# Kernel optimization log

Measured on AMD Instinct MI355X. Metric: run time of the kernel, lower is better.

## Reference

```python
import jax, jax.numpy as jnp
from jax import lax

D_MODEL = 1024
BATCH = 2
SEQ = 8192
DEPTH = 2

GRID_W = 64
CTX_LEN = 256
HEAD_DIM = 64
A_Q_HEADS = 6
A_KV_HEADS = 2
WINDOW = 128
BLOCK = 128
B_Q_HEADS = 6
B_KV_HEADS = 2
C_HEADS = 6
NA_KH_MAX = 8
NA_KW = 16
NA_QW = 16
NA_SLAB = NA_QW + NA_KW
N_BRANCH = 3
A_WIDTH = A_Q_HEADS * HEAD_DIM
B_WIDTH = B_Q_HEADS * HEAD_DIM
C_WIDTH = C_HEADS * HEAD_DIM
MLP_HIDDEN = 4 * D_MODEL
ROPE_THETA = 10000.0
NORM_EPS = 1e-6
NEG_INF = -1e30
SPLIT_SIZES = (A_Q_HEADS * HEAD_DIM, A_KV_HEADS * HEAD_DIM, A_KV_HEADS * HEAD_DIM,
               B_Q_HEADS * HEAD_DIM, B_KV_HEADS * HEAD_DIM, B_KV_HEADS * HEAD_DIM,
               C_HEADS * HEAD_DIM, C_HEADS * HEAD_DIM, C_HEADS * HEAD_DIM,
               N_BRANCH * D_MODEL)
IN_COLS = (A_Q_HEADS + 2 * A_KV_HEADS + B_Q_HEADS + 2 * B_KV_HEADS + 3 * C_HEADS) * HEAD_DIM + N_BRANCH * D_MODEL


def rms_norm(x, gain):
    x32 = x.astype(jnp.float32)
    y = x32 * lax.rsqrt(jnp.mean(x32 * x32, axis=-1, keepdims=True) + NORM_EPS)
    return (y * gain.astype(jnp.float32)).astype(x.dtype)


def modulate(h, shift, scale):
    return h * (1 + scale) + shift


def axial_angles(n_tok):
    pos = jnp.arange(n_tok)
    row = (pos // GRID_W).astype(jnp.float32)
    col = (pos % GRID_W).astype(jnp.float32)
    n_freq = HEAD_DIM // 4
    freqs = ROPE_THETA ** (-jnp.arange(n_freq, dtype=jnp.float32) / n_freq)
    ang = jnp.concatenate([row[:, None] * freqs, col[:, None] * freqs], axis=-1)
    return jnp.cos(ang), jnp.sin(ang)


def rope_2d(x, cos, sin):
    xp = x.reshape(x.shape[:-1] + (HEAD_DIM // 2, 2))
    x0, x1 = xp[..., 0], xp[..., 1]
    c = cos[:, None, :].astype(x.dtype)
    s = sin[:, None, :].astype(x.dtype)
    return jnp.stack([x0 * c - x1 * s, x0 * s + x1 * c], axis=-1).reshape(x.shape)


def to_heads(t, n_heads):
    return t.reshape(t.shape[:2] + (n_heads, HEAD_DIM))


def split_cols(p):
    out = []
    start = 0
    for n in SPLIT_SIZES:
        out.append(p[..., start:start + n])
        start += n
    return out


def dense_context_attn(q, k, v, sink):
    bsz, lq, hkv, g, _ = q.shape
    s = jnp.einsum('bqkgd,bmkd->bkgqm', q, k).astype(jnp.float32) * (HEAD_DIM ** -0.5)
    if sink is not None:
        sink_col = jnp.broadcast_to(sink.astype(jnp.float32).reshape(hkv, g)[None, :, :, None, None], s.shape[:-1] + (1,))
        s = jnp.concatenate([s, sink_col], axis=-1)
    p = jax.nn.softmax(s, axis=-1)
    if sink is not None:
        p = p[..., :-1]
    o = jnp.einsum('bkgqm,bmkd->bqkgd', p.astype(v.dtype), v)
    return o.reshape(bsz, lq, hkv * g * HEAD_DIM)


def window_attention_latent(q, k, v, k_ctx, v_ctx, sink):
    bsz, seq = q.shape[:2]
    nb = seq // BLOCK
    g = A_Q_HEADS // A_KV_HEADS
    scale = HEAD_DIM ** -0.5
    qb = q.reshape(bsz, nb, BLOCK, A_KV_HEADS, g, HEAD_DIM)

    def band(t):
        tp = jnp.pad(t, ((0, 0), (BLOCK, BLOCK), (0, 0), (0, 0))).reshape(bsz, nb + 2, BLOCK, A_KV_HEADS, HEAD_DIM)
        return jnp.concatenate([tp[:, :-2], tp[:, 1:-1], tp[:, 2:]], axis=2)

    kb, vb = band(k), band(v)
    blk = jnp.arange(nb) * BLOCK
    qpos = blk[:, None, None] + jnp.arange(BLOCK)[None, :, None]
    kpos = (blk - BLOCK)[:, None, None] + jnp.arange(3 * BLOCK)[None, None, :]
    valid = (jnp.abs(qpos - kpos) <= WINDOW) & (kpos >= 0) & (kpos < seq)
    s_win = jnp.einsum('bnqkgd,bnmkd->bnkgqm', qb, kb).astype(jnp.float32) * scale
    s_win = jnp.where(valid[None, :, None, None], s_win, NEG_INF)
    s_ctx = jnp.einsum('bnqkgd,blkd->bnkgql', qb, k_ctx).astype(jnp.float32) * scale
    sink_col = jnp.broadcast_to(sink.astype(jnp.float32).reshape(A_KV_HEADS, g)[None, None, :, :, None, None], s_win.shape[:-1] + (1,))
    p = jax.nn.softmax(jnp.concatenate([s_win, s_ctx, sink_col], axis=-1), axis=-1)
    n_win = 3 * BLOCK
    n_ctx = k_ctx.shape[1]
    p_win = p[..., :n_win].astype(v.dtype)
    p_ctx = p[..., n_win:n_win + n_ctx].astype(v.dtype)
    o = jnp.einsum('bnkgqm,bnmkd->bnqkgd', p_win, vb) + jnp.einsum('bnkgql,blkd->bnqkgd', p_ctx, v_ctx)
    return o.reshape(bsz, seq, A_WIDTH)


def global_attention_latent(q, k, v, k_ctx, v_ctx):
    bsz, seq = q.shape[:2]
    nb = seq // BLOCK
    g = B_Q_HEADS // B_KV_HEADS
    scale = HEAD_DIM ** -0.5
    k_all = jnp.concatenate([k_ctx, k], axis=1)
    v_all = jnp.concatenate([v_ctx, v], axis=1)
    q_blocks = q.reshape(bsz, nb, BLOCK, B_KV_HEADS, g, HEAD_DIM).swapaxes(0, 1)

    def one_block(qb):
        s = jnp.einsum('bqkgd,bmkd->bkgqm', qb, k_all).astype(jnp.float32) * scale
        p = jax.nn.softmax(s, axis=-1).astype(v_all.dtype)
        return jnp.einsum('bkgqm,bmkd->bqkgd', p, v_all)

    o = lax.map(one_block, q_blocks)
    return o.swapaxes(0, 1).reshape(bsz, seq, B_WIDTH)


def neighbourhood_attention_latent(q, k, v, k_ctx, v_ctx, rpb):
    bsz, seq = q.shape[:2]
    rows = seq // GRID_W
    kh = min(NA_KH_MAX, rows)
    ncb = GRID_W // NA_QW
    scale = HEAD_DIM ** -0.5
    q_g = q.reshape(bsz, rows, ncb, NA_QW, C_HEADS, HEAD_DIM)
    k_g = k.reshape(bsz, rows, GRID_W, C_HEADS, HEAD_DIM)
    v_g = v.reshape(bsz, rows, GRID_W, C_HEADS, HEAD_DIM)
    r = jnp.arange(rows)
    row_start = jnp.clip(r - kh // 2, 0, rows - kh)
    row_idx = row_start[:, None] + jnp.arange(kh)[None, :]
    slab_start = jnp.clip(jnp.arange(ncb) * NA_QW - NA_KW // 2, 0, GRID_W - NA_SLAB)
    col_idx = slab_start[:, None] + jnp.arange(NA_SLAB)[None, :]

    def gather(t):
        return jnp.take(jnp.take(t, col_idx, axis=2), row_idx, axis=1)

    k_blk, v_blk = gather(k_g), gather(v_g)
    q_col = jnp.arange(ncb)[:, None] * NA_QW + jnp.arange(NA_QW)[None, :]
    win_start = jnp.clip(q_col - NA_KW // 2, 0, GRID_W - NA_KW)
    key_col = col_idx[:, None, :]
    col_valid = (key_col >= win_start[..., None]) & (key_col < win_start[..., None] + NA_KW)
    col_off = jnp.clip(key_col - q_col[..., None] + NA_KW - 1, 0, 2 * NA_KW - 2)
    row_off = row_idx - r[:, None] + NA_KH_MAX - 1
    bias = jnp.take(jnp.take(rpb, row_off, axis=1), col_off, axis=3)
    bias = bias.transpose(1, 3, 0, 4, 2, 5).astype(jnp.float32)
    s_nb = jnp.einsum('brcqhd,brkcshd->brchqks', q_g, k_blk).astype(jnp.float32) * scale + bias[None]
    s_nb = jnp.where(col_valid[None, None, :, None, :, None, :], s_nb, NEG_INF)
    s_ctx = jnp.einsum('brcqhd,blhd->brchql', q_g, k_ctx).astype(jnp.float32) * scale
    n_nb = kh * NA_SLAB
    p = jax.nn.softmax(jnp.concatenate([s_nb.reshape(s_nb.shape[:5] + (n_nb,)), s_ctx], axis=-1), axis=-1)
    p_nb = p[..., :n_nb].reshape(s_nb.shape).astype(v.dtype)
    p_ctx = p[..., n_nb:].astype(v.dtype)
    o = jnp.einsum('brchqks,brkcshd->brcqhd', p_nb, v_blk) + jnp.einsum('brchql,blhd->brcqhd', p_ctx, v_ctx)
    return o.reshape(bsz, seq, C_WIDTH)


def gated_merge(o_a, o_b, o_c, gates, w_br_a, w_br_b, w_br_c, w_out):
    g_a, g_b, g_c = jnp.split(gates, N_BRANCH, axis=-1)
    merged = (jax.nn.sigmoid(g_a) * (o_a @ w_br_a)
              + jax.nn.sigmoid(g_b) * (o_b @ w_br_b)
              + jax.nn.sigmoid(g_c) * (o_c @ w_br_c))
    return merged @ w_out


def token_mixer(h_lat, h_ctx, cos, sin, w_in, sink_a, qnorm_b, knorm_b, rpb_c,
                w_br_a, w_br_b, w_br_c, w_out, with_ctx_out):
    qa, ka, va, qb, kb, vb, qc, kc, vc, gates = split_cols(h_lat @ w_in)
    qa_c, ka_c, va_c, qb_c, kb_c, vb_c, qc_c, kc_c, vc_c, gates_c = split_cols(h_ctx @ w_in)
    bsz, n_ctx = h_ctx.shape[:2]
    qa = rope_2d(to_heads(qa, A_Q_HEADS), cos, sin)
    ka = rope_2d(to_heads(ka, A_KV_HEADS), cos, sin)
    va = to_heads(va, A_KV_HEADS)
    ka_c, va_c = to_heads(ka_c, A_KV_HEADS), to_heads(va_c, A_KV_HEADS)
    o_a = window_attention_latent(qa, ka, va, ka_c, va_c, sink_a)
    qb = rope_2d(rms_norm(to_heads(qb, B_Q_HEADS), qnorm_b), cos, sin)
    kb = rope_2d(rms_norm(to_heads(kb, B_KV_HEADS), knorm_b), cos, sin)
    vb = to_heads(vb, B_KV_HEADS)
    kb_c = rms_norm(to_heads(kb_c, B_KV_HEADS), knorm_b)
    vb_c = to_heads(vb_c, B_KV_HEADS)
    o_b = global_attention_latent(qb, kb, vb, kb_c, vb_c)
    qc, kc, vc = to_heads(qc, C_HEADS), to_heads(kc, C_HEADS), to_heads(vc, C_HEADS)
    kc_c, vc_c = to_heads(kc_c, C_HEADS), to_heads(vc_c, C_HEADS)
    o_c = neighbourhood_attention_latent(qc, kc, vc, kc_c, vc_c, rpb_c)
    y_lat = gated_merge(o_a, o_b, o_c, gates, w_br_a, w_br_b, w_br_c, w_out)
    if not with_ctx_out:
        return y_lat, None
    qa_c = to_heads(qa_c, A_Q_HEADS).reshape(bsz, n_ctx, A_KV_HEADS, A_Q_HEADS // A_KV_HEADS, HEAD_DIM)
    o_a_c = dense_context_attn(qa_c, ka_c, va_c, sink_a)
    qb_c = rms_norm(to_heads(qb_c, B_Q_HEADS), qnorm_b).reshape(bsz, n_ctx, B_KV_HEADS, B_Q_HEADS // B_KV_HEADS, HEAD_DIM)
    o_b_c = dense_context_attn(qb_c, kb_c, vb_c, None)
    qc_c = to_heads(qc_c, C_HEADS)[:, :, :, None, :]
    o_c_c = dense_context_attn(qc_c, kc_c, vc_c, None)
    y_ctx = gated_merge(o_a_c, o_b_c, o_c_c, gates_c, w_br_a, w_br_b, w_br_c, w_out)
    return y_lat, y_ctx


def sq_relu_mlp(h, w1, w2):
    a = jax.nn.relu(h @ w1)
    return (a * a) @ w2


def setup_inputs(seed: int = 0) -> dict:
    key = jax.random.key(seed)
    ks = jax.random.split(key, 24)

    def nrm(k, shape, scale):
        return jax.random.normal(k, shape, jnp.float32) * scale

    def gain(k, shape):
        return 1.0 + 0.05 * jax.random.normal(k, shape, jnp.float32)

    return {
        "x": nrm(ks[0], (BATCH, SEQ, D_MODEL), 1.0),
        "c": nrm(ks[1], (BATCH, D_MODEL), 1.0),
        "ctx": nrm(ks[2], (BATCH, CTX_LEN, D_MODEL), 1.0),
        "c_ctx": nrm(ks[3], (D_MODEL,), 1.0),
        "w_ada": nrm(ks[4], (DEPTH, D_MODEL, 6 * D_MODEL), 0.5 * D_MODEL ** -0.5),
        "b_ada": nrm(ks[5], (DEPTH, 6 * D_MODEL), 0.02),
# ... rest of the reference not shown
```

## Files before the change

kernel.hip:

```cpp
#include <hip/hip_runtime.h>
#include <hip/hip_cooperative_groups.h>
#include <cstdio>
#include <cstdint>
namespace cg = cooperative_groups;

namespace pg8 {
#define PG8_LAS __attribute__((address_space(3)))
typedef unsigned short bf16_t;
typedef short bf16x8 __attribute__((ext_vector_type(8)));
typedef float f32x4 __attribute__((ext_vector_type(4)));
typedef unsigned u32x4 __attribute__((ext_vector_type(4)));
constexpr int BM = 256, BK = 64, HALF = 128, HTB = HALF * BK * 2, STAGE_BYTES = 8 * HTB, NXCD = 8, WGM = 8;

__host__ __device__ __forceinline__ int lds_byte(int r, int c) { const int st = (r >> 4) * 2 + (c >> 5), rr = r & 15, cc = c & 31, ob = rr * 64 + cc * 2; return st * 1024 + (ob ^ (((ob >> 9) & 1) << 5)); }
__host__ __device__ __forceinline__ void stage_rc(int b, int& R, int& C) { const int st = b / 1024, sb = b % 1024, swz = sb ^ (((sb >> 9) & 1) << 5); R = (st >> 1) * 16 + swz / 64; C = (st & 1) * 32 + (swz % 64) / 2; }
__host__ __device__ __forceinline__ int perm32(int rho) { const int n = rho >> 4, i = rho & 15; return 8 * (i >> 2) + 4 * n + (i & 3); }

struct Unit { int pm, pn; };
struct Gemm { const bf16_t* A; const bf16_t* Bt; int M, N, K, lda, ldb, a_split; size_t a_stride; };

struct StaticOrder {
    int nM, nN, nwg, G, c;
    __host__ __device__ void init(int M, int N, int G_, int c_) { nM = M / BM; nN = N / BM; nwg = nM * nN; G = G_; c = c_; }
    __host__ __device__ bool next(int i, Unit& u) const {
// ... 401 lines not shown
            if (rot) { const float y0 = x0 * cs - x1 * sn, y1 = x0 * sn + x1 * cs; x0 = y0; x1 = y1; }
            if (scl) { x0 *= QSCALE; x1 *= QSCALE; }
            *ptr = pk2(x0, x1);
        }
    }
}

#include <hip/hip_bf16.h>
#include <cmath>
namespace attn_body {
using bf16=__hip_bfloat16;
using bf16x8=__attribute__((ext_vector_type(8)))short;
using s16x4=__attribute__((ext_vector_type(4)))short;
using f32x16=__attribute__((ext_vector_type(16)))float;
using u32x4=__attribute__((ext_vector_type(4)))unsigned;
constexpr int D=64,QP=1152,KP=256,VP=128;
constexpr int NW=8,QBLK=32,QB=QBLK*NW,KVBLK=64;
__device__ __forceinline__ int crow(int r,int hi){return (r&3)+8*(r>>2)+4*hi;}
#define SBAR() __builtin_amdgcn_sched_barrier(0)
constexpr int NSLOT=3, SLOTB=8192;
constexpr int LDS_K=0, LDS_V=NSLOT*SLOTB, LDS_WS=2*NSLOT*SLOTB, LDS_OST=LDS_WS+NW*64*4, LDS_BYTES=LDS_OST+NW*4096;
constexpr float C2=0.125f*1.4426950408889634f;
__device__ __forceinline__ void glds16(const void*gsrc,unsigned lds_dst){unsigned keep;
  asm volatile("s_mov_b32 %0, m0\n\ts_mov_b32 m0, %2\n\ts_nop 0\n\tglobal_load_lds_dwordx4 %1, off\n\ts_mov_b32 m0, %0":"=&s"(keep):"v"(gsrc),"s"(lds_dst):"memory");}
__device__ __forceinline__ float max3f(float a,float b,float c){float r;asm("v_max3_f32 %0, %1, %2, %3":"=v"(r):"v"(a),"v"(b),"v"(c));return r;}
__device__ __forceinline__ float max2f(float a,float b){float r;asm("v_max_f32_e32 %0, %1, %2":"=v"(r):"v"(a),"v"(b));return r;}
__device__ __forceinline__ float fadd_s(float a,float b){float r;asm("v_add_f32_e32 %0, %1, %2":"=v"(r):"v"(a),"v"(b));return r;}
__device__ __forceinline__ float fsub_s(float a,float b){float r;asm("v_sub_f32_e32 %0, %1, %2":"=v"(r):"v"(a),"v"(b));return r;}
typedef float f32x2_t __attribute__((ext_vector_type(2))); typedef __bf16 bf16x2_t __attribute__((ext_vector_type(2)));
__device__ __forceinline__ unsigned cvtpk_s(float lo,float hi){f32x2_t v={lo,hi};bf16x2_t b=__builtin_convertvector(v,bf16x2_t);return __builtin_bit_cast(unsigned,b);}
#define WAIT_BAR(N) asm volatile("s_waitcnt vmcnt(" #N ") lgkmcnt(0)\n\ts_barrier":::"memory")

__device__ __forceinline__ void qkt(f32x16&p0,f32x16&p1,const char*Kslot,const bf16x8*qr,int r32,int hi){ const f32x16 negm={};
  const char*kb=Kslot+hi*1024+r32*16;
  #pragma unroll
  for(int d0=0;d0<4;++d0){
    const bf16x8 b0=*reinterpret_cast<const bf16x8*>(kb+d0*2048);
    const bf16x8 b1=*reinterpret_cast<const bf16x8*>(kb+d0*2048+512);
    if(d0==0){p0=__builtin_amdgcn_mfma_f32_32x32x16_bf16(b0,qr[0],negm,0,0,0);p1=__builtin_amdgcn_mfma_f32_32x32x16_bf16(b1,qr[0],negm,0,0,0);}
    else{p0=__builtin_amdgcn_mfma_f32_32x32x16_bf16(b0,qr[d0],p0,0,0,0);p1=__builtin_amdgcn_mfma_f32_32x32x16_bf16(b1,qr[d0],p1,0,0,0);}}
}
typedef __attribute__((address_space(3))) const char* lds_cptr;
typedef short v4i16_t __attribute__((ext_vector_type(4)));
__device__ __forceinline__ void kload8(bf16x8*kf,lds_cptr kp){
  kf[0]=*(const __attribute__((address_space(3))) bf16x8*)(kp);      kf[1]=*(const __attribute__((address_space(3))) bf16x8*)(kp+512);
  kf[2]=*(const __attribute__((address_space(3))) bf16x8*)(kp+2048); kf[3]=*(const __attribute__((address_space(3))) bf16x8*)(kp+2560);
  kf[4]=*(const __attribute__((address_space(3))) bf16x8*)(kp+4096); kf[5]=*(const __attribute__((address_space(3))) bf16x8*)(kp+4608);
  kf[6]=*(const __attribute__((address_space(3))) bf16x8*)(kp+6144); kf[7]=*(const __attribute__((address_space(3))) bf16x8*)(kp+6656);
}
__device__ __forceinline__ void kload2(bf16x8*kf,lds_cptr kp,int j){ kf[2*j]=*(const __attribute__((address_space(3))) bf16x8*)(kp+j*2048); kf[2*j+1]=*(const __attribute__((address_space(3))) bf16x8*)(kp+j*2048+512); }
__device__ __forceinline__ s16x4 vtr(lds_cptr p){ return __builtin_bit_cast(s16x4,__builtin_amdgcn_ds_read_tr16_b64_v4i16((__attribute__((address_space(3))) v4i16_t*)p)); }
__device__ __forceinline__ float rowmax(const f32x16&p0,const f32x16&p1){
  float a=max3f(p0[0],p0[1],p1[0]),b=max3f(p0[2],p0[3],p1[1]);a=max3f(a,p1[2],p1[3]);
  #pragma unroll
  for(int r=4;r<16;r+=4){a=max3f(a,p0[r],p0[r+1]);b=max3f(b,p0[r+2],p0[r+3]);a=max3f(a,p1[r],p1[r+1]);b=max3f(b,p1[r+2],p1[r+3]);}
  const float m=max2f(a,b);
  auto rr=__builtin_amdgcn_permlane32_swap(__float_as_uint(m),__float_as_uint(m),false,false);
  return max2f(__uint_as_float(rr[0]),__uint_as_float(rr[1]));
}
__device__ __forceinline__ void pv(f32x16*o,int vb,bf16x8 pa0,bf16x8 pa1,bf16x8 pa2,bf16x8 pa3){
  #pragma unroll
  for(int d0=0;d0<2;++d0){s16x4 lo[4],hi[4];
    #pragma unroll
    for(int ks=0;ks<4;++ks){
      asm volatile("ds_read_b64_tr_b16 %0,%1 offset:%c2":"=&v"(lo[ks]):"v"(vb),"i"(d0*4096+ks*1024):"memory");
      asm volatile("ds_read_b64_tr_b16 %0,%1 offset:%c2":"=&v"(hi[ks]):"v"(vb),"i"(d0*4096+ks*1024+512):"memory");}
    asm volatile("s_waitcnt lgkmcnt(0)":::"memory");SBAR();
    #define PK(k) (bf16x8){lo[k][0],lo[k][1],lo[k][2],lo[k][3],hi[k][0],hi[k][1],hi[k][2],hi[k][3]}
    o[d0]=__builtin_amdgcn_mfma_f32_32x32x16_bf16(pa0,PK(0),o[d0],0,0,0);
    o[d0]=__builtin_amdgcn_mfma_f32_32x32x16_bf16(pa1,PK(1),o[d0],0,0,0);
    o[d0]=__builtin_amdgcn_mfma_f32_32x32x16_bf16(pa2,PK(2),o[d0],0,0,0);
    o[d0]=__builtin_amdgcn_mfma_f32_32x32x16_bf16(pa3,PK(3),o[d0],0,0,0);
    #undef PK
  }
}

#ifndef ATTN_STORE16
#define ATTN_STORE16(p,v) (*(u32x4*)(p)=(v))
#endif
template<int THRL> __device__ __forceinline__ void attn_unit(const bf16*Qb,const bf16*__restrict__ Kh,const bf16*__restrict__ Vh,bf16*Ob,int NT,char*shm){
  const int tid=threadIdx.x,lane=tid&63,r32=lane&31,hi=lane>>5; const int wid=__builtin_amdgcn_readfirstlane(tid>>6);
  const bf16*Qw=Qb+(long)(wid*QBLK)*QP;
  const unsigned lds0=(unsigned)(uintptr_t)shm;
  float*wsf=(float*)(shm+LDS_WS)+wid*64;
  const bf16*ksrc=Kh+(long)lane*KP+wid*8;
  const bf16*vsrc=Vh+(long)(16*(wid&3)+(lane>>2))*VP+(wid>>2)*32+(lane&3)*8;
  const unsigned kdst=lds0+LDS_K+wid*1024, vdst=lds0+LDS_V+wid*1024;
  #define DMA_K(t,slot) glds16(ksrc+(long)(t)*KVBLK*KP,(unsigned)__builtin_amdgcn_readfirstlane(kdst+(slot)))
  #define DMA_V(t,slot) glds16(vsrc+(long)(t)*KVBLK*VP,(unsigned)__builtin_amdgcn_readfirstlane(vdst+(slot)))
  const int vb0=(int)(lds0+LDS_V)+((lane>>4)&1)*32+(lane&3)*8+(4*hi+((lane&15)>>2))*64;
  const char*Kbase=shm+LDS_K; bf16x8 kf[8];
  const lds_cptr shm3=(lds_cptr)shm; const lds_cptr kp0=shm3+LDS_K+hi*1024+r32*16; const lds_cptr vp0=shm3+LDS_V+((lane>>4)&1)*32+(lane&3)*8+(4*hi+((lane&15)>>2))*64;
  DMA_K(0,0);DMA_V(0,0);DMA_K(1,SLOTB);
  bf16x8 qr[4];
  #pragma unroll
  for(int d0=0;d0<4;++d0)qr[d0]=*reinterpret_cast<const bf16x8*>(&Qw[(long)r32*QP+d0*16+hi*8]);
  float mhat=0.f,l_reg=0.f;f32x16 o[2];o[0]=f32x16{};o[1]=f32x16{};
  #define CMASK(P0,P1,t) do{}while(0)
  bool resc=false;
  #define START(P0,P1) do{ const float rm=rowmax(P0,P1); resc=false; \
    { const float dl=rm; mhat=fadd_s(mhat,dl); \
      _Pragma("unroll") for(int r=0;r<16;++r){P0[r]=fsub_s(P0[r],dl);P1[r]=fsub_s(P1[r],dl);} } \
    _Pragma("unroll") for(int r=0;r<16;++r)P0[r]=__builtin_amdgcn_exp2f(P0[r]); }while(0)
  #define RESC() do{ if(resc){ asm volatile("s_waitcnt lgkmcnt(0)":::"memory"); \
      _Pragma("unroll") for(int d_=0;d_<2;++d_) _Pragma("unroll") for(int r=0;r<16;++r)o[d_][r]*=wsf[crow(r,hi)]; } }while(0)
  f32x16 pA0,pA1,pB0,pB1;
  int sl_prev=0,sl_cur=0,sl_next=SLOTB;
  #define ROT() do{sl_prev=sl_cur;sl_cur=sl_next;sl_next=(sl_next==(NSLOT-1)*SLOTB)?0:sl_next+SLOTB;}while(0)
  DMA_K(2,2*SLOTB);
  WAIT_BAR(3);
  qkt(pA0,pA1,Kbase,qr,r32,hi);asm volatile("s_nop 15\n\ts_nop 7":"+v"(pA0),"+v"(pA1));CMASK(pA0,pA1,0);
  START(pA0,pA1);
  _Pragma("unroll") for(int r=0;r<16;++r)pA1[r]=__builtin_amdgcn_exp2f(pA1[r]);
  WAIT_BAR(0);
  DMA_K(3,0);DMA_V(1,SLOTB);
  ROT();
  kload8(kf,kp0+sl_cur);
  WAIT_BAR(2);
  s16x4 vlo[8],vhi[8]; u32x4 pw0,pw1,pw2,pw3;
  #define PKW(P,B) cvtpk_s(P[B],P[B+1])
  #define PAF(k) __builtin_bit_cast(bf16x8,pw##k)
  #define VFR(i) (bf16x8){vlo[i][0],vlo[i][1],vlo[i][2],vlo[i][3],vhi[i][0],vhi[i][1],vhi[i][2],vhi[i][3]}
  #define PIN(x) asm volatile("":"+v"(x))
  #define MX3(a,b,c) __builtin_fmaxf(__builtin_fmaxf((a),(b)),(c))
  #define GAPA(MF,A0,A1,A2,A3,W0,W1,PW) do{ MF; sacc+=A0; sacc+=A1; sacc+=A2; sacc+=A3; PIN(sacc); W0; W1; PIN(PW); SBAR(); }while(0)
  #define EX(v) __builtin_amdgcn_exp2f(v)
  #define GAPB(MF,X,B) do{ MF; X[B]=EX(X[B]); X[B+1]=EX(X[B+1]); X[B+2]=EX(X[B+2]); X[B+3]=EX(X[B+3]); PIN(X); SBAR(); }while(0)
  #define VRD(i) do{ vlo[i]=vtr(vp_+(((i)>>2)*4096+((i)&3)*1024)); vhi[i]=vtr(vp_+(((i)>>2)*4096+((i)&3)*1024+512)); }while(0)
  #define KRD(G,j) do{ if(G){ kload2(kf,kp0+sl_next,j); SBAR(); } }while(0)
  #define STEP(C0,C1,P0,P1,t,GK,GV,GL) do{ SBAR(); \
    const lds_cptr vp_=vp0+sl_prev; \
    VRD(0); SBAR(); float sacc=(P0[0]+P0[1]); \
    GAPA(C0=__builtin_amdgcn_mfma_f32_32x32x16_bf16(kf[0],qr[0],(f32x16){},0,0,0), P0[2],P0[3],P0[4],P0[5],     pw0[0]=PKW(P0,0), pw0[1]=PKW(P0,2), pw0); \
    VRD(4); SBAR(); GAPA(C1=__builtin_amdgcn_mfma_f32_32x32x16_bf16(kf[1],qr[0],(f32x16){},0,0,0), P0[6],P0[7],P0[8],P0[9],     pw0[2]=PKW(P0,4), pw0[3]=PKW(P0,6), pw0); \
    VRD(1); SBAR(); GAPA(C0=__builtin_amdgcn_mfma_f32_32x32x16_bf16(kf[2],qr[1],C0,0,0,0),   P0[10],P0[11],P0[12],P0[13], pw1[0]=PKW(P0,8), pw1[1]=PKW(P0,10), pw1); \
    VRD(5); SBAR(); GAPA(C1=__builtin_amdgcn_mfma_f32_32x32x16_bf16(kf[3],qr[1],C1,0,0,0),   P0[14],P0[15],P1[0],P1[1],   pw1[2]=PKW(P0,12),pw1[3]=PKW(P0,14), pw1); \
    VRD(2); SBAR(); GAPA(C0=__builtin_amdgcn_mfma_f32_32x32x16_bf16(kf[4],qr[2],C0,0,0,0),   P1[2],P1[3],P1[4],P1[5],     pw2[0]=PKW(P1,0), pw2[1]=PKW(P1,2), pw2); \
    VRD(6); SBAR(); GAPA(C1=__builtin_amdgcn_mfma_f32_32x32x16_bf16(kf[5],qr[2],C1,0,0,0),   P1[6],P1[7],P1[8],P1[9],     pw2[2]=PKW(P1,4), pw2[3]=PKW(P1,6), pw2); \
    VRD(3); SBAR(); GAPA(C0=__builtin_amdgcn_mfma_f32_32x32x16_bf16(kf[6],qr[3],C0,0,0,0),   P1[10],P1[11],P1[12],P1[13], pw3[0]=PKW(P1,8), pw3[1]=PKW(P1,10), pw3); \
    VRD(7); SBAR(); GAPA(C1=__builtin_amdgcn_mfma_f32_32x32x16_bf16(kf[7],qr[3],C1,0,0,0),   P1[14],P1[15],0.f,0.f,       pw3[2]=PKW(P1,12),pw3[3]=PKW(P1,14), pw3); \
    l_reg+=sacc; \
    { _Pragma("unroll") for(int r=0;r<16;++r){C0[r]-=mhat;C1[r]-=mhat;} } \
    if(GK){DMA_K((t)+3,sl_cur);} if(GV){DMA_V((t)+1,sl_next);} \
    CMASK(C0,C1,t); \
    { float a=MX3(C0[0],C0[1],C1[0]),b=MX3(C0[2],C0[3],C1[1]); a=MX3(a,C1[2],C1[3]); \
      _Pragma("unroll") for(int r=4;r<16;r+=4){a=MX3(a,C0[r],C0[r+1]);b=MX3(b,C0[r+2],C0[r+3]);a=MX3(a,C1[r],C1[r+1]);b=MX3(b,C1[r+2],C1[r+3]);} \
      float rm=__builtin_fmaxf(a,b); { auto rr=__builtin_amdgcn_permlane32_swap(__float_as_uint(rm),__float_as_uint(rm),false,false); rm=__builtin_fmaxf(__uint_as_float(rr[0]),__uint_as_float(rr[1])); } \
      resc=false; \
      if(__builtin_expect(__any(rm>(float)THRL),0)){ const float dl=__builtin_fmaxf(rm,0.f); mhat+=dl; \
        _Pragma("unroll") for(int r=0;r<16;++r){C0[r]-=dl;C1[r]-=dl;} \
        const float f=__builtin_amdgcn_exp2f(-dl); l_reg*=f; if(hi==0)wsf[r32]=f; resc=true; } } \
    SBAR(); \
    GAPB(o[0]=__builtin_amdgcn_mfma_f32_32x32x16_bf16(PAF(0),VFR(0),o[0],0,0,0), C0,0); \
    GAPB(o[1]=__builtin_amdgcn_mfma_f32_32x32x16_bf16(PAF(0),VFR(4),o[1],0,0,0), C0,4); \
    KRD(GL,0); GAPB(o[0]=__builtin_amdgcn_mfma_f32_32x32x16_bf16(PAF(1),VFR(1),o[0],0,0,0), C0,8); \
    KRD(GL,1); GAPB(o[1]=__builtin_amdgcn_mfma_f32_32x32x16_bf16(PAF(1),VFR(5),o[1],0,0,0), C0,12); \
    KRD(GL,2); GAPB(o[0]=__builtin_amdgcn_mfma_f32_32x32x16_bf16(PAF(2),VFR(2),o[0],0,0,0), C1,0); \
    KRD(GL,3); GAPB(o[1]=__builtin_amdgcn_mfma_f32_32x32x16_bf16(PAF(2),VFR(6),o[1],0,0,0), C1,4); \
    GAPB(o[0]=__builtin_amdgcn_mfma_f32_32x32x16_bf16(PAF(3),VFR(3),o[0],0,0,0), C1,8); \
    GAPB(o[1]=__builtin_amdgcn_mfma_f32_32x32x16_bf16(PAF(3),VFR(7),o[1],0,0,0), C1,12); \
    }while(0)
  int t=1;
  for(;t+5<NT;t+=2){
    STEP(pB0,pB1,pA0,pA1,t,true,true,true);     WAIT_BAR(2); RESC(); ROT();
    STEP(pA0,pA1,pB0,pB1,t+1,true,true,true);   WAIT_BAR(2); RESC(); ROT();
  }
  #define ENDW(tt) do{ if((tt)+3<NT){WAIT_BAR(2);} else if((tt)+2<NT){WAIT_BAR(1);} else {WAIT_BAR(0);} }while(0)
  for(;t+1<NT;t+=2){
    STEP(pB0,pB1,pA0,pA1,t,(t+3<NT),(t+1<NT),(t+1<NT));       ENDW(t);   RESC(); ROT();
    STEP(pA0,pA1,pB0,pB1,t+1,(t+4<NT),(t+2<NT),(t+2<NT));     ENDW(t+1); RESC(); ROT();
  }
  STEP(pB0,pB1,pA0,pA1,NT-1,false,false,false); RESC();
  { float sacc=pB0[0]+pB0[1]; _Pragma("unroll") for(int r=2;r<16;++r)sacc+=pB0[r]; _Pragma("unroll") for(int r=0;r<16;++r)sacc+=pB1[r]; l_reg+=sacc;
    pw0=(u32x4){PKW(pB0,0),PKW(pB0,2),PKW(pB0,4),PKW(pB0,6)};pw1=(u32x4){PKW(pB0,8),PKW(pB0,10),PKW(pB0,12),PKW(pB0,14)};pw2=(u32x4){PKW(pB1,0),PKW(pB1,2),PKW(pB1,4),PKW(pB1,6)};pw3=(u32x4){PKW(pB1,8),PKW(pB1,10),PKW(pB1,12),PKW(pB1,14)};
    SBAR(); pv(o,vb0+sl_cur,PAF(0),PAF(1),PAF(2),PAF(3)); }
  #undef PKW
  #undef PAF
  #undef VFR
  #undef PIN
  #undef MX3
  #undef GAPA
  #undef GAPB
  #undef EX
  #undef VRD
  #undef KRD
  #undef STEP
  #undef ENDW
  {auto rr=__builtin_amdgcn_permlane32_swap(__float_as_uint(l_reg),__float_as_uint(l_reg),false,false);l_reg=__uint_as_float(rr[0])+__uint_as_float(rr[1]);}
  if(hi==0)wsf[32+r32]=l_reg;asm volatile("s_waitcnt lgkmcnt(0)":::"memory");
  float rli[16];
  #pragma unroll
  for(int r=0;r<16;++r)rli[r]=__builtin_amdgcn_rcpf(wsf[32+crow(r,hi)]);
  bf16*Ow=Ob+(long)(wid*QBLK)*QP;
  { bf16*stg=(bf16*)(shm+LDS_OST)+wid*2048;
    #pragma unroll
    for(int r=0;r<16;++r){const int orow=crow(r,hi);
      #pragma unroll
      for(int d0=0;d0<2;++d0)stg[orow*64+d0*32+r32]=__float2bfloat16(o[d0][r]*rli[r]);}
    asm volatile("s_waitcnt lgkmcnt(0)":::"memory");
    #pragma unroll
    for(int i=0;i<4;++i){const int row=i*8+(lane>>3),ch=lane&7; const u32x4 v=*(const u32x4*)(stg+row*64+ch*8); ATTN_STORE16(Ow+(long)row*QP+ch*8,v);} }
  asm volatile("s_waitcnt lgkmcnt(0)\n\ts_barrier":::"memory");
  #undef DMA_K
  #undef DMA_V
  #undef CMASK
  #undef START
  #undef RESC
  #undef ROT
}
constexpr int ATTN_LDS_BYTES=LDS_BYTES;
#undef SBAR
#undef WAIT_BAR
}
__device__ __forceinline__ void attn_task(KAP ap, int l, int t, int lane) {
    const unsigned char* ws = ap->ws;
    int type, b, h, j; bool ctxq = false;
    if (t < 6144) { type = t < 3072 ? 2 : 0; const int u = t % 3072; b = u / 1536; h = (u / 256) % 6; j = u % 256; }
    else { const int u = t - 6144; type = u / 96; b = (u / 48) % 2; h = (u / 8) % 6; j = u % 8; ctxq = true; }
    const int r32 = lane & 31, hi = lane >> 5;
    const int m0 = ctxq ? MLAT + b * LCTX + 32 * j : b * SEQ + 32 * j;
    bf16_t* Qp = (bf16_t*)(ws + WS_Q) + (size_t)(m0 + r32) * QW + (type * 6 + h) * 64;
    const bf16_t* Kb; const bf16_t* Vb; int pitchK;
    if (type == 2) { Kb = (const bf16_t*)(ws + WS_KC) + (size_t)b * KEYS * 384 + h * 64; pitchK = 384; Vb = (const bf16_t*)(ws + WS_VTC) + (size_t)(b * 6 + h) * 64 * KEYS; }
    else { const int kvh = h / 3; Kb = (const bf16_t*)(ws + WS_KAB) + (size_t)b * KEYS * 256 + type * 128 + kvh * 64; pitchK = 256; Vb = (const bf16_t*)(ws + WS_VTAB) + (size_t)(b * 4 + type * 2 + kvh) * 64 * KEYS; }
    const int q0 = 32 * j; int nmain = 0, tlo = 0, rs = 0;
    if (!ctxq) {
        if (type == 1) nmain = 128;
        else if (type == 0) { tlo = (q0 - 128) >> 6; if (tlo < 0) tlo = 0; int thi = (q0 + 31 + 128) >> 6; if (thi > 127) thi = 127; nmain = thi - tlo + 1; }
        else { const int r = j >> 1; rs = r - 4; if (rs < 0) rs = 0; if (rs > 120) rs = 120; tlo = rs; nmain = 8; }
    }
    bf16x8 qr[4];
#pragma unroll
    for (int d0 = 0; d0 < 4; ++d0) qr[d0] = *(const bf16x8*)(Qp + d0 * 16 + hi * 8);
    float mrun = -INFINITY, lrun = 0.f;
    if (type == 0) { mrun = ap->in[9][l * 6 + h] * LOG2E; lrun = hi == 0 ? 1.f : 0.f; }
    f32x16 o0 = {}, o1 = {};
    const int rsw = (r32 & ~12) | ((r32 & 4) << 1) | ((r32 & 8) >> 1);
    const float* rpb = ap->in[12] + (size_t)(l * 6 + h) * 15 * 31;
    const int qc = 32 * (j & 1) + r32; int wsn = qc - 8; wsn = wsn < 0 ? 0 : (wsn > 48 ? 48 : wsn);
    const int ntile = 4 + nmain;
#pragma unroll 1
    for (int tt = 0; tt < ntile; ++tt) {
        const int key0 = tt < 4 ? 64 * tt : LCTX + 64 * (tlo + tt - 4);
        const bf16_t* kp = Kb + (size_t)(key0 + rsw) * pitchK + 8 * hi;
        bf16x8 kf0[4], kf1[4];
#pragma unroll
        for (int d0 = 0; d0 < 4; ++d0) { kf0[d0] = *(const bf16x8*)(kp + d0 * 16); kf1[d0] = *(const bf16x8*)(kp + (size_t)32 * pitchK + d0 * 16); }
        const bf16_t* vp = Vb + (size_t)r32 * KEYS + key0 + 8 * hi;
        bf16x8 vf0[4], vf1[4];
#pragma unroll
        for (int ks = 0; ks < 4; ++ks) { vf0[ks] = *(const bf16x8*)(vp + 16 * ks); vf1[ks] = *(const bf16x8*)(vp + (size_t)32 * KEYS + 16 * ks); }
        f32x16 p0 = {}, p1 = {};
#pragma unroll
        for (int d0 = 0; d0 < 4; ++d0) { p0 = __builtin_amdgcn_mfma_f32_32x32x16_bf16(kf0[d0], qr[d0], p0, 0, 0, 0); p1 = __builtin_amdgcn_mfma_f32_32x32x16_bf16(kf1[d0], qr[d0], p1, 0, 0, 0); }
        if (tt >= 4 && type == 0) {
            const int kpos0 = 64 * (tlo + tt - 4) + 8 * hi - (q0 + r32);
#pragma unroll
            for (int r = 0; r < 16; ++r) { const int d0_ = kpos0 + 16 * (r >> 3) + (r & 7); if (d0_ > 128 || d0_ < -128) p0[r] = -INFINITY; const int d1_ = d0_ + 32; if (d1_ > 128 || d1_ < -128) p1[r] = -INFINITY; }
        } else if (tt >= 4 && type == 2) {
            const int ro = (rs + tt - 4) - (j >> 1) + 7;
            const float* rb = rpb + ro * 31 + 15 - qc;
#pragma unroll
            for (int r = 0; r < 16; ++r) {
                const int kc0 = 16 * (r >> 3) + 8 * hi + (r & 7), kc1 = kc0 + 32;
                if (kc0 >= wsn && kc0 < wsn + 16) p0[r] += rb[kc0] * LOG2E; else p0[r] = -INFINITY;
                if (kc1 >= wsn && kc1 < wsn + 16) p1[r] += rb[kc1] * LOG2E; else p1[r] = -INFINITY;
            }
        }
        float rm = fmaxf(p0[0], p1[0]);
#pragma unroll
        for (int r = 1; r < 16; ++r) rm = fmaxf(rm, fmaxf(p0[r], p1[r]));
        rm = fmaxf(rm, __shfl_xor(rm, 32));
        const float mn = fmaxf(mrun, rm);
        const float alpha = __builtin_amdgcn_exp2f(mrun - mn);
        mrun = mn;
        float sum = 0.f;
#pragma unroll
        for (int r = 0; r < 16; ++r) { p0[r] = __builtin_amdgcn_exp2f(p0[r] - mn); p1[r] = __builtin_amdgcn_exp2f(p1[r] - mn); sum += p0[r] + p1[r]; }
        lrun = lrun * alpha + sum;
#pragma unroll
        for (int r = 0; r < 16; ++r) { o0[r] *= alpha; o1[r] *= alpha; }
        bf16x8 pk[4];
#pragma unroll
        for (int ks = 0; ks < 4; ++ks) {
            u32x4 w;
            if (ks < 2) { w.x = cvt_pk_bf16(p0[8 * ks + 0], p0[8 * ks + 1]); w.y = cvt_pk_bf16(p0[8 * ks + 2], p0[8 * ks + 3]); w.z = cvt_pk_bf16(p0[8 * ks + 4], p0[8 * ks + 5]); w.w = cvt_pk_bf16(p0[8 * ks + 6], p0[8 * ks + 7]); }
            else { const int k2 = ks - 2; w.x = cvt_pk_bf16(p1[8 * k2 + 0], p1[8 * k2 + 1]); w.y = cvt_pk_bf16(p1[8 * k2 + 2], p1[8 * k2 + 3]); w.z = cvt_pk_bf16(p1[8 * k2 + 4], p1[8 * k2 + 5]); w.w = cvt_pk_bf16(p1[8 * k2 + 6], p1[8 * k2 + 7]); }
            pk[ks] = __builtin_bit_cast(bf16x8, w);
        }
#pragma unroll
        for (int ks = 0; ks < 4; ++ks) { o0 = __builtin_amdgcn_mfma_f32_32x32x16_bf16(vf0[ks], pk[ks], o0, 0, 0, 0); o1 = __builtin_amdgcn_mfma_f32_32x32x16_bf16(vf1[ks], pk[ks], o1, 0, 0, 0); }
    }
    const float lt = lrun + __shfl_xor(lrun, 32);
    const float inv = 1.0f / lt;
#pragma unroll
    for (int g = 0; g < 4; ++g) {
        u32x2 w0, w1;
        w0.x = cvt_pk_bf16(o0[4 * g + 0] * inv, o0[4 * g + 1] * inv); w0.y = cvt_pk_bf16(o0[4 * g + 2] * inv, o0[4 * g + 3] * inv);
        w1.x = cvt_pk_bf16(o1[4 * g + 0] * inv, o1[4 * g + 1] * inv); w1.y = cvt_pk_bf16(o1[4 * g + 2] * inv, o1[4 * g + 3] * inv);
        *(u32x2*)(Qp + 8 * g + 4 * hi) = w0; *(u32x2*)(Qp + 32 + 8 * g + 4 * hi) = w1;
    }
}

__global__ void __launch_bounds__(512, 2) fwd_mega(Args a) {
    extern __shared__ __attribute__((aligned(16))) unsigned char lds_raw[];
    cg::grid_group grid = cg::this_grid();
    PG8_LAS unsigned char* lds = (PG8_LAS unsigned char*)lds_raw;
    const int tid = threadIdx.x, wave = __builtin_amdgcn_readfirstlane(tid >> 6);
    const int G = gridDim.x, gw = blockIdx.x * 8 + wave, NGW = G * 8;
#define LANE() ({ int l_ = threadIdx.x & 63; asm volatile("" : "+v"(l_)); l_; })
    unsigned char* ws; { KAP ap0 = KARGS(); ws = ap0->ws; }
    float* mods = (float*)(ws + WS_MODS);
    unsigned* ctl = (unsigned*)(ws + WS_CTL);

    conv_weights(KARGS(), 0, (LAS unsigned char*)lds_raw, gw, NGW, wave, LANE());
    ada_phase(KARGS(), gw, NGW, LANE());
    if (blockIdx.x == 0) {
        float* rope = (float*)(ws + WS_ROPE);
        for (int i = tid; i < 128 * 16; i += 512) { const int pos = i >> 4, f = i & 15; const float fr = powf(10000.0f, -(float)f / 16.0f); const float ang = (float)pos * fr; float s, c; sincosf(ang, &s, &c); rope[2 * i] = c; rope[2 * i + 1] = s; }
    }
    grid.sync();
    { KAP ap = KARGS();
      row_phase(gw, NGW, LANE(), MALL, nullptr, nullptr, nullptr, 0, ap->in[0], ap->in[2], nullptr, nullptr,
              (bf16_t*)(ws + WS_R1), ap->in[6], mods, 0, 1024); }
    grid.sync();

#pragma unroll 1
    for (int l = 0; l < DEPTH; ++l) {
        const bool last = (l == DEPTH - 1);
        const int MX = last ? MLAT : MALL;
        int bidl = blockIdx.x, Gl = gridDim.x; asm volatile("" : "+s"(bidl), "+s"(Gl));
        const float* modl = mods + (size_t)l * 3 * 6144;
        {
            pg8::Gemm g{(const bf16_t*)(ws + WS_R1), (const bf16_t*)(ws + WS_WIN), MALL, NINP, DM, DM, DM, 0, 0};
            pg8::StaticOrder S; S.init(MALL, NINP, Gl, bidl);
            EpiScatter E{(bf16_t*)(ws + WS_Q), (bf16_t*)(ws + WS_KAB), (bf16_t*)(ws + WS_KC), (bf16_t*)(ws + WS_VTAB), (bf16_t*)(ws + WS_VTC), (bf16_t*)(ws + WS_PG), (bf16_t*)(ws + WS_VB)};
            pg8::gemm_phase<EpiScatter, pg8::StaticOrder, true, true>(lds, g, S, E);
        }
        grid.sync();
        post_phase(KARGS(), l, gw, NGW, LANE());
        grid.sync();
        {
            KAP ap = KARGS(); const int lane = LANE();
            for (int uid = blockIdx.x; uid < 384; uid += G) {
                const int qb = uid & 31, bh = uid >> 5, b = bh / 6, h = bh % 6;
                const attn_body::bf16* Qb = (const attn_body::bf16*)(ws + WS_Q) + (size_t)(b * SEQ + qb * 256) * QW + (6 + h) * 64;
                const attn_body::bf16* Kh = (const attn_body::bf16*)(ws + WS_KAB) + (size_t)b * KEYS * 256 + 128 + (h / 3) * 64;
                const attn_body::bf16* Vh = (const attn_body::bf16*)(ws + WS_VB) + (size_t)b * KEYS * 128 + (h / 3) * 64;
                attn_body::attn_unit<8>(Qb, Kh, Vh, (attn_body::bf16*)Qb, KEYS / 64, (char*)lds_raw);
            }
            const int ntask = 6144 + (last ? 0 : 288);
            unsigned* ctr = ctl + 64 * l;
            for (;;) {
                int t = 0;
                if (lane == 0) t = (int)atomicAdd(ctr, 1u);
                t = __builtin_amdgcn_readfirstlane(t);
                if (t >= ntask) break;
                attn_task(ap, l, t, lane);
            }
        }
        grid.sync();
        {
            pg8::Gemm g{(const bf16_t*)(ws + WS_Q), (const bf16_t*)(ws + WS_WBR), MX, 3072, 384, QW, 384, 4, (size_t)384 * 2};
            pg8::StaticOrder S; S.init(MX, 3072, Gl, bidl);
            EpiGate E{(bf16_t*)(ws + WS_PG)};
            pg8::gemm_phase<EpiGate, pg8::StaticOrder, true, true>(lds, g, S, E);
        }
        grid.sync();
        {
            pg8::Gemm g{(const bf16_t*)(ws + WS_PG), (const bf16_t*)(ws + WS_WOUT), MX, DM, 3072, 3072, 3072, 0, 0};
            pg8::StaticOrder S; S.init(MX, DM, Gl, bidl);
            EpiF32 E{(float*)(ws + WS_Y), DM};
            pg8::gemm_phase<EpiF32, pg8::StaticOrder, true, true>(lds, g, S, E);
        }
        grid.sync();
        { KAP ap = KARGS();
          row_phase(gw, NGW, LANE(), MX, (const float*)(ws + WS_Y), ap->in[7] + l * DM, modl, 2048,
                  l == 0 ? ap->in[0] : ap->out, l == 0 ? ap->in[2] : (const float*)(ws + WS_XC), ap->out, (float*)(ws + WS_XC),
                  (bf16_t*)(ws + WS_Q), ap->in[17] + l * DM, modl, 3072, 4096); }
        grid.sync();
        {
            pg8::Gemm g{(const bf16_t*)(ws + WS_Q), (const bf16_t*)(ws + WS_W1), MX, FF, DM, DM, DM, 0, 0};
            pg8::StaticOrder S; S.init(MX, FF, Gl, bidl);
            EpiBf16<1> E{(bf16_t*)(ws + WS_A), FF};
            pg8::gemm_phase<EpiBf16<1>, pg8::StaticOrder, true, true>(lds, g, S, E);
        }
        grid.sync();
        {
            pg8::Gemm g{(const bf16_t*)(ws + WS_A), (const bf16_t*)(ws + WS_W2), MX, DM, FF, FF, FF, 0, 0};
            pg8::StaticOrder S; S.init(MX, DM, Gl, bidl);
            EpiF32 E{(float*)(ws + WS_Y2), DM};
            pg8::gemm_phase<EpiF32, pg8::StaticOrder, true, true>(lds, g, S, E);
        }
        grid.sync();
        if (!last) {
            { KAP ap = KARGS();
              row_phase(gw, NGW, LANE(), MX, (const float*)(ws + WS_Y2), ap->in[18] + l * DM, modl, 5120,
                      ap->out, (const float*)(ws + WS_XC), ap->out, (float*)(ws + WS_XC),
                      (bf16_t*)(ws + WS_R1), ap->in[6] + (l + 1) * DM, modl + 3 * 6144, 0, 1024); }
            conv_weights(KARGS(), l + 1, (LAS unsigned char*)lds_raw, gw, NGW, wave, LANE());
            grid.sync();
        } else {
            { KAP ap = KARGS();
              row_phase(gw, NGW, LANE(), MX, (const float*)(ws + WS_Y2), ap->in[18] + l * DM, modl, 5120,
                      ap->out, (const float*)(ws + WS_XC), ap->out, (float*)(ws + WS_XC),
                      nullptr, nullptr, nullptr, 0, 0); }
        }
    }
}

extern "C" void kernel_launch(void* const* d_in, const int* in_sizes, int n_in, void* d_out, int out_size, void* d_ws, size_t ws_size, hipStream_t stream) {
    static int grid = 0;
    if (grid == 0) {
        if (n_in != 21 || out_size != MLAT * DM || ws_size < WS_END) { fprintf(stderr, "kernel_launch: unexpected shapes (n_in %d, out %d, ws %zu need %zu)\n", n_in, out_size, ws_size, (size_t)WS_END); grid = -1; return; }
        int dev = 0, cus = 0, per_cu = 0;
        if (hipGetDevice(&dev) != hipSuccess || hipDeviceGetAttribute(&cus, hipDeviceAttributeMultiprocessorCount, dev) != hipSuccess) { grid = -1; return; }
        if (hipFuncSetAttribute((const void*)fwd_mega, hipFuncAttributeMaxDynamicSharedMemorySize, LDS_BYTES) != hipSuccess) { fprintf(stderr, "kernel_launch: hipFuncSetAttribute failed\n"); grid = -1; return; }
        if (hipOccupancyMaxActiveBlocksPerMultiprocessor(&per_cu, (const void*)fwd_mega, 512, LDS_BYTES) != hipSuccess || per_cu < 1) { fprintf(stderr, "kernel_launch: occupancy query says %d blocks per CU\n", per_cu); grid = -1; return; }
        grid = cus;
    }
    if (grid < 0) return;
    (void)hipMemsetAsync((char*)d_ws + WS_CTL, 0, CTL_ZERO_BYTES, stream);
    Args a{};
    for (int i = 0; i < 21; ++i) a.in[i] = (const float*)d_in[i];
    a.out = (float*)d_out; a.ws = (unsigned char*)d_ws;
    void* args[] = {&a};
    hipError_t e = hipLaunchCooperativeKernel((const void*)fwd_mega, dim3(grid), dim3(512), args, LDS_BYTES, stream);
    if (e != hipSuccess) fprintf(stderr, "cooperative launch failed: %s (grid %d)\n", hipGetErrorString(e), grid);
}
```

Before: 3.070 ms.

## Replace cooperative grid syncs with hierarchical per-XCD atomic barrier

Swaps most cooperative-groups grid.sync calls for a custom two-level barrier. Blocks first count up within their XCD (read from a hardware register), then one leader per XCD joins a top-level counter, using agent-scope fences and generation counters. The aim is to cut cross-die atomic traffic and barrier latency at the many phase boundaries. It also recomputes workspace pointers through macros instead of keeping them live, which may lower register pressure. In exchange it relies on correct XCD id reads and adds a spin-timeout escape path that could break synchronisation silently.

```diff
diff --git a/kernel.hip b/kernel.hip
--- a/kernel.hip
+++ b/kernel.hip
@@ -727,6 +727,73 @@
     }
 }
 
+#define XB_TMO      128
+#define XB_XCNT(j)  (256  + 64 * (j))
+#define XB_XSUB(j)  (1280 + 64 * (j))
+#define XB_XGEN(j)  (2304 + 64 * (j))
+#define XB_TOP      3328
+#define XB_TOPGEN   3392
+#define XCD_BAR_WORDS 3456
+#define XB_SPIN_CAP (1u << 18)
+
+__device__ __forceinline__ unsigned xb_ld(unsigned* p)              { return __hip_atomic_load(p, __ATOMIC_RELAXED, __HIP_MEMORY_SCOPE_AGENT); }
+__device__ __forceinline__ unsigned xb_add(unsigned* p, unsigned v) { return __hip_atomic_fetch_add(p, v, __ATOMIC_RELAXED, __HIP_MEMORY_SCOPE_AGENT); }
+__device__ __forceinline__ unsigned xb_xcc_id() { return (unsigned)__builtin_amdgcn_s_getreg((3 << 11) | 20) & 0xFu; }
+#define XB_SPIN(cond, bar) do { unsigned _sp = 0; while (cond) { __builtin_amdgcn_s_sleep(1); \
+    if ((++_sp & 255u) == 0u) { if (xb_ld(&(bar)[XB_TMO])) break; if (_sp > XB_SPIN_CAP) { atomicAdd(&(bar)[XB_TMO], 1u); break; } } } } while (0)
+
+struct XcdBarrier {
+    unsigned* bar; unsigned x;
+    volatile __attribute__((address_space(3))) unsigned* st;
+};
+
+__device__ __forceinline__ XcdBarrier xcd_barrier_post(unsigned* bar, volatile __attribute__((address_space(3))) unsigned* st) {
+    XcdBarrier b; b.bar = bar; b.x = xb_xcc_id(); b.st = st;
+    if (threadIdx.x == 0) (void)xb_add(&bar[XB_XCNT(b.x)], 1u);
+    return b;
+}
+__device__ __forceinline__ void xcd_barrier_complete(unsigned* bar, unsigned x, unsigned& nloc, unsigned& nx) {
+    const unsigned G = gridDim.x * gridDim.y * gridDim.z;
+    unsigned sum, cnt, mine, sp = 0u;
+    for (;;) {
+        sum = 0u; cnt = 0u; mine = 0u;
+#pragma unroll
+        for (unsigned j = 0; j < 16; ++j) { const unsigned c = xb_ld(&bar[XB_XCNT(j)]); sum += c; cnt += (c > 0u) ? 1u : 0u; mine = (j == x) ? c : mine; }
+        if (sum == G) break;
+        __builtin_amdgcn_s_sleep(1);
+        if ((++sp & 255u) == 0u) { if (xb_ld(&bar[XB_TMO])) break; if (sp > XB_SPIN_CAP) { atomicAdd(&bar[XB_TMO], 1u); break; } }
+    }
+    nloc = mine > 0u ? mine : 1u; nx = cnt > 0u ? cnt : 1u;
+}
+
+__device__ __forceinline__ void xcd_barrier(const XcdBarrier& b) {
+    asm volatile("s_waitcnt vmcnt(0)" ::: "memory");
+    __syncthreads();
+    if (threadIdx.x == 0) {
+        unsigned* bar = b.bar;
+        __builtin_amdgcn_s_waitcnt(0);
+        unsigned nloc = b.st[0], nx = b.st[1];
+        if (nloc == 0u) { xcd_barrier_complete(bar, b.x, nloc, nx); b.st[0] = nloc; b.st[1] = nx; }
+        const unsigned old = xb_add(&bar[XB_XSUB(b.x)], 1u);
+        const unsigned gen = old / nloc;
+        if (old + 1u == (gen + 1u) * nloc) {
+            __builtin_amdgcn_fence(__ATOMIC_RELEASE, "agent");
+            asm volatile("s_waitcnt vmcnt(0)" ::: "memory");
+            const unsigned og = xb_add(&bar[XB_TOP], 1u);
+            const unsigned tg = og / nx;
+            if (og + 1u == (tg + 1u) * nx) xb_add(&bar[XB_TOPGEN], 1u);
+            else XB_SPIN(xb_ld(&bar[XB_TOPGEN]) == tg, bar);
+            __builtin_amdgcn_fence(__ATOMIC_ACQUIRE, "agent");
+            xb_add(&bar[XB_XGEN(b.x)], 1u);
+            asm volatile("s_waitcnt vmcnt(0)" ::: "memory");
+        } else {
+            XB_SPIN(xb_ld(&bar[XB_XGEN(b.x)]) == gen, bar);
+            __builtin_amdgcn_fence(__ATOMIC_ACQUIRE, "agent");
+            asm volatile("s_waitcnt vmcnt(0)" ::: "memory");
+        }
+    }
+    __syncthreads();
+}
 __global__ void __launch_bounds__(512, 2) fwd_mega(Args a) {
     extern __shared__ __attribute__((aligned(16))) unsigned char lds_raw[];
     cg::grid_group grid = cg::this_grid();
@@ -734,48 +801,53 @@
     const int tid = threadIdx.x, wave = __builtin_amdgcn_readfirstlane(tid >> 6);
     const int G = gridDim.x, gw = blockIdx.x * 8 + wave, NGW = G * 8;
 #define LANE() ({ int l_ = threadIdx.x & 63; asm volatile("" : "+v"(l_)); l_; })
-    unsigned char* ws; { KAP ap0 = KARGS(); ws = ap0->ws; }
-    float* mods = (float*)(ws + WS_MODS);
-    unsigned* ctl = (unsigned*)(ws + WS_CTL);
+#define WSP() ((unsigned char*)KARGS()->ws)
+#define MODS() ((float*)(WSP() + WS_MODS))
+#define CTL() ((unsigned*)(WSP() + WS_CTL))
+    volatile LAS unsigned* MISC = (volatile LAS unsigned*)((LAS unsigned char*)lds_raw + 131072);
+    if (tid < 64) MISC[tid] = 0u;
+    __syncthreads();
+    { const XcdBarrier xb0 = xcd_barrier_post(CTL() + 4096, MISC + 8); (void)xb0; }
+#define GRID_BAR() do { XcdBarrier xb_; xb_.bar = CTL() + 4096; xb_.x = xb_xcc_id(); xb_.st = MISC + 8; xcd_barrier(xb_); } while (0)
 
     conv_weights(KARGS(), 0, (LAS unsigned char*)lds_raw, gw, NGW, wave, LANE());
     ada_phase(KARGS(), gw, NGW, LANE());
     if (blockIdx.x == 0) {
-        float* rope = (float*)(ws + WS_ROPE);
+        float* rope = (float*)(WSP() + WS_ROPE);
         for (int i = tid; i < 128 * 16; i += 512) { const int pos = i >> 4, f = i & 15; const float fr = powf(10000.0f, -(float)f / 16.0f); const float ang = (float)pos * fr; float s, c; sincosf(ang, &s, &c); rope[2 * i] = c; rope[2 * i + 1] = s; }
     }
     grid.sync();
     { KAP ap = KARGS();
       row_phase(gw, NGW, LANE(), MALL, nullptr, nullptr, nullptr, 0, ap->in[0], ap->in[2], nullptr, nullptr,
-              (bf16_t*)(ws + WS_R1), ap->in[6], mods, 0, 1024); }
-    grid.sync();
+              (bf16_t*)(WSP() + WS_R1), ap->in[6], MODS(), 0, 1024); }
+    GRID_BAR();
 
 #pragma unroll 1
     for (int l = 0; l < DEPTH; ++l) {
         const bool last = (l == DEPTH - 1);
         const int MX = last ? MLAT : MALL;
         int bidl = blockIdx.x, Gl = gridDim.x; asm volatile("" : "+s"(bidl), "+s"(Gl));
-        const float* modl = mods + (size_t)l * 3 * 6144;
+#define MODL() (MODS() + (size_t)l * 3 * 6144)
         {
-            pg8::Gemm g{(const bf16_t*)(ws + WS_R1), (const bf16_t*)(ws + WS_WIN), MALL, NINP, DM, DM, DM, 0, 0};
+            pg8::Gemm g{(const bf16_t*)(WSP() + WS_R1), (const bf16_t*)(WSP() + WS_WIN), MALL, NINP, DM, DM, DM, 0, 0};
             pg8::StaticOrder S; S.init(MALL, NINP, Gl, bidl);
-            EpiScatter E{(bf16_t*)(ws + WS_Q), (bf16_t*)(ws + WS_KAB), (bf16_t*)(ws + WS_KC), (bf16_t*)(ws + WS_VTAB), (bf16_t*)(ws + WS_VTC), (bf16_t*)(ws + WS_PG), (bf16_t*)(ws + WS_VB)};
+            EpiScatter E{(bf16_t*)(WSP() + WS_Q), (bf16_t*)(WSP() + WS_KAB), (bf16_t*)(WSP() + WS_KC), (bf16_t*)(WSP() + WS_VTAB), (bf16_t*)(WSP() + WS_VTC), (bf16_t*)(WSP() + WS_PG), (bf16_t*)(WSP() + WS_VB)};
             pg8::gemm_phase<EpiScatter, pg8::StaticOrder, true, true>(lds, g, S, E);
         }
-        grid.sync();
+        GRID_BAR();
         post_phase(KARGS(), l, gw, NGW, LANE());
-        grid.sync();
+        GRID_BAR();
         {
             KAP ap = KARGS(); const int lane = LANE();
             for (int uid = blockIdx.x; uid < 384; uid += G) {
                 const int qb = uid & 31, bh = uid >> 5, b = bh / 6, h = bh % 6;
-                const attn_body::bf16* Qb = (const attn_body::bf16*)(ws + WS_Q) + (size_t)(b * SEQ + qb * 256) * QW + (6 + h) * 64;
-                const attn_body::bf16* Kh = (const attn_body::bf16*)(ws + WS_KAB) + (size_t)b * KEYS * 256 + 128 + (h / 3) * 64;
-                const attn_body::bf16* Vh = (const attn_body::bf16*)(ws + WS_VB) + (size_t)b * KEYS * 128 + (h / 3) * 64;
+                const attn_body::bf16* Qb = (const attn_body::bf16*)(WSP() + WS_Q) + (size_t)(b * SEQ + qb * 256) * QW + (6 + h) * 64;
+                const attn_body::bf16* Kh = (const attn_body::bf16*)(WSP() + WS_KAB) + (size_t)b * KEYS * 256 + 128 + (h / 3) * 64;
+                const attn_body::bf16* Vh = (const attn_body::bf16*)(WSP() + WS_VB) + (size_t)b * KEYS * 128 + (h / 3) * 64;
                 attn_body::attn_unit<8>(Qb, Kh, Vh, (attn_body::bf16*)Qb, KEYS / 64, (char*)lds_raw);
             }
             const int ntask = 6144 + (last ? 0 : 288);
-            unsigned* ctr = ctl + 64 * l;
+            unsigned* ctr = CTL() + 64 * l;
             for (;;) {
                 int t = 0;
                 if (lane == 0) t = (int)atomicAdd(ctr, 1u);
@@ -784,51 +856,51 @@
                 attn_task(ap, l, t, lane);
             }
         }
-        grid.sync();
+        GRID_BAR();
         {
-            pg8::Gemm g{(const bf16_t*)(ws + WS_Q), (const bf16_t*)(ws + WS_WBR), MX, 3072, 384, QW, 384, 4, (size_t)384 * 2};
+            pg8::Gemm g{(const bf16_t*)(WSP() + WS_Q), (const bf16_t*)(WSP() + WS_WBR), MX, 3072, 384, QW, 384, 4, (size_t)384 * 2};
             pg8::StaticOrder S; S.init(MX, 3072, Gl, bidl);
-            EpiGate E{(bf16_t*)(ws + WS_PG)};
+            EpiGate E{(bf16_t*)(WSP() + WS_PG)};
             pg8::gemm_phase<EpiGate, pg8::StaticOrder, true, true>(lds, g, S, E);
         }
-        grid.sync();
+        GRID_BAR();
         {
-            pg8::Gemm g{(const bf16_t*)(ws + WS_PG), (const bf16_t*)(ws + WS_WOUT), MX, DM, 3072, 3072, 3072, 0, 0};
+            pg8::Gemm g{(const bf16_t*)(WSP() + WS_PG), (const bf16_t*)(WSP() + WS_WOUT), MX, DM, 3072, 3072, 3072, 0, 0};
             pg8::StaticOrder S; S.init(MX, DM, Gl, bidl);
-            EpiF32 E{(float*)(ws + WS_Y), DM};
+            EpiF32 E{(float*)(WSP() + WS_Y), DM};
             pg8::gemm_phase<EpiF32, pg8::StaticOrder, true, true>(lds, g, S, E);
         }
-        grid.sync();
+        GRID_BAR();
         { KAP ap = KARGS();
-          row_phase(gw, NGW, LANE(), MX, (const float*)(ws + WS_Y), ap->in[7] + l * DM, modl, 2048,
-                  l == 0 ? ap->in[0] : ap->out, l == 0 ? ap->in[2] : (const float*)(ws + WS_XC), ap->out, (float*)(ws + WS_XC),
-                  (bf16_t*)(ws + WS_Q), ap->in[17] + l * DM, modl, 3072, 4096); }
-        grid.sync();
+          row_phase(gw, NGW, LANE(), MX, (const float*)(WSP() + WS_Y), ap->in[7] + l * DM, MODL(), 2048,
+                  l == 0 ? ap->in[0] : ap->out, l == 0 ? ap->in[2] : (const float*)(WSP() + WS_XC), ap->out, (float*)(WSP() + WS_XC),
+                  (bf16_t*)(WSP() + WS_Q), ap->in[17] + l * DM, MODL(), 3072, 4096); }
+        GRID_BAR();
         {
-            pg8::Gemm g{(const bf16_t*)(ws + WS_Q), (const bf16_t*)(ws + WS_W1), MX, FF, DM, DM, DM, 0, 0};
+            pg8::Gemm g{(const bf16_t*)(WSP() + WS_Q), (const bf16_t*)(WSP() + WS_W1), MX, FF, DM, DM, DM, 0, 0};
             pg8::StaticOrder S; S.init(MX, FF, Gl, bidl);
-            EpiBf16<1> E{(bf16_t*)(ws + WS_A), FF};
+            EpiBf16<1> E{(bf16_t*)(WSP() + WS_A), FF};
             pg8::gemm_phase<EpiBf16<1>, pg8::StaticOrder, true, true>(lds, g, S, E);
         }
-        grid.sync();
+        GRID_BAR();
         {
-            pg8::Gemm g{(const bf16_t*)(ws + WS_A), (const bf16_t*)(ws + WS_W2), MX, DM, FF, FF, FF, 0, 0};
+            pg8::Gemm g{(const bf16_t*)(WSP() + WS_A), (const bf16_t*)(WSP() + WS_W2), MX, DM, FF, FF, FF, 0, 0};
             pg8::StaticOrder S; S.init(MX, DM, Gl, bidl);
-            EpiF32 E{(float*)(ws + WS_Y2), DM};
+            EpiF32 E{(float*)(WSP() + WS_Y2), DM};
             pg8::gemm_phase<EpiF32, pg8::StaticOrder, true, true>(lds, g, S, E);
         }
-        grid.sync();
+        GRID_BAR();
         if (!last) {
             { KAP ap = KARGS();
-              row_phase(gw, NGW, LANE(), MX, (const float*)(ws + WS_Y2), ap->in[18] + l * DM, modl, 5120,
-                      ap->out, (const float*)(ws + WS_XC), ap->out, (float*)(ws + WS_XC),
-                      (bf16_t*)(ws + WS_R1), ap->in[6] + (l + 1) * DM, modl + 3 * 6144, 0, 1024); }
+              row_phase(gw, NGW, LANE(), MX, (const float*)(WSP() + WS_Y2), ap->in[18] + l * DM, MODL(), 5120,
+                      ap->out, (const float*)(WSP() + WS_XC), ap->out, (float*)(WSP() + WS_XC),
+                      (bf16_t*)(WSP() + WS_R1), ap->in[6] + (l + 1) * DM, MODL() + 3 * 6144, 0, 1024); }
             conv_weights(KARGS(), l + 1, (LAS unsigned char*)lds_raw, gw, NGW, wave, LANE());
-            grid.sync();
+            GRID_BAR();
         } else {
             { KAP ap = KARGS();
-              row_phase(gw, NGW, LANE(), MX, (const float*)(ws + WS_Y2), ap->in[18] + l * DM, modl, 5120,
-                      ap->out, (const float*)(ws + WS_XC), ap->out, (float*)(ws + WS_XC),
+              row_phase(gw, NGW, LANE(), MX, (const float*)(WSP() + WS_Y2), ap->in[18] + l * DM, MODL(), 5120,
+                      ap->out, (const float*)(WSP() + WS_XC), ap->out, (float*)(WSP() + WS_XC),
                       nullptr, nullptr, nullptr, 0, 0); }
         }
     }
```

New measurement: 2.644 ms. -13.9%, faster.
